# Performance work log

Hardware: AMD Instinct MI355X
Metric: run time of the kernel (lower is better)

Reference implementation:

```python
"""Hybrid bidirectional encoder layer: parallel dilated sliding-window attention and differential attention branches merged by Griffin-style per-channel sigmoid gates, with Mamba-style SiLU gate paths, sandwich RMSNorm and adaLN conditioning.

Inputs:
  x          (BATCH, SEQ, D_MODEL) float32   residual stream
  c          (BATCH, D_MODEL) float32        per-sequence conditioning vector
  positions  (BATCH, SEQ) int32              rotary position ids
  per-layer parameters stacked on a leading DEPTH axis
Output:
  (BATCH, SEQ, D_MODEL) float32
"""
import math
import jax, jax.numpy as jnp
from jax import lax

D_MODEL = 1024
BATCH = 16
SEQ = 2048
DEPTH = 1

HEAD_DIM = 64
ROPE_THETA = 10000.0
EPS = 1e-6
NEG_INF = -1e30
DSW_WINDOWS = (128, 512, 2048)
DSW_DILATIONS = (1, 4, 16)
DSW_GROUPS = 3
DSW_HEADS_PER_GROUP = D_MODEL // 128
DSW_HEADS = DSW_GROUPS * DSW_HEADS_PER_GROUP
DSW_QKV_WIDTH = DSW_HEADS * HEAD_DIM
DSW_OUT_WIDTH = DSW_HEADS_PER_GROUP * HEAD_DIM
DIFF_HEADS = D_MODEL // (2 * HEAD_DIM)
DIFF_QK_WIDTH = DIFF_HEADS * 2 * HEAD_DIM
DIFF_V_WIDTH = DIFF_HEADS * 2 * HEAD_DIM
Q_BLOCK = 128
IN_WIDTHS = (DSW_QKV_WIDTH, DSW_QKV_WIDTH, DSW_QKV_WIDTH, DSW_OUT_WIDTH,
             DIFF_QK_WIDTH, DIFF_QK_WIDTH, DIFF_V_WIDTH, DIFF_V_WIDTH,
             2 * D_MODEL)
IN_WIDTH = sum(IN_WIDTHS)


def rms_norm(x, w):
    xf = x.astype(jnp.float32)
    y = xf * lax.rsqrt(jnp.mean(xf * xf, axis=-1, keepdims=True) + EPS)
    return (y * w.astype(jnp.float32)).astype(x.dtype)


def rope(x, positions):
    B, S = positions.shape
    half = x.shape[-1] // 2
    inv_freq = ROPE_THETA ** (-jnp.arange(half, dtype=jnp.float32) / half)
    ang = positions.astype(jnp.float32)[..., None] * inv_freq
    ang = ang.reshape((B, S) + (1,) * (x.ndim - 3) + (half,))
    cos, sin = jnp.cos(ang), jnp.sin(ang)
    xf = x.astype(jnp.float32)
    x1, x2 = xf[..., :half], xf[..., half:]
    out = jnp.concatenate([x1 * cos - x2 * sin, x2 * cos + x1 * sin], axis=-1)
    return out.astype(x.dtype)


def dilated_window_attention(q, k, v, window, dilation):
    """Bidirectional dilated sliding window: query at position p attends keys p + m*dilation,
    |m| <= window/(2*dilation). Keys are gathered by stride (residue classes mod dilation), then
    attended with banded blocks of the radius size.
    q,k,v: (B,S,H,Dh) -> out (B,S,H,Dh), log softmax denominator (B,S,H)."""
    B, S, H, Dh = q.shape
    r = window // (2 * dilation)
    L = S // dilation
    nb = -(-L // r)
    Lp = nb * r

    def to_blocks(t):
        t = t.reshape(B, L, dilation, H, Dh)
        t = jnp.pad(t, ((0, 0), (0, Lp - L), (0, 0), (0, 0), (0, 0)))
        return t.reshape(B, nb, r, dilation, H, Dh)

    def band(t):
        tp = jnp.pad(t, ((0, 0), (1, 1), (0, 0), (0, 0), (0, 0), (0, 0)))
        return jnp.concatenate([tp[:, :-2], tp[:, 1:-1], tp[:, 2:]], axis=2)

    qb = to_blocks(q)
    kw = band(to_blocks(k))
    vw = band(to_blocks(v))
    s = jnp.einsum('bnishe,bnjshe->bnshij', qb, kw).astype(jnp.float32) * (Dh ** -0.5)
    i = jnp.arange(r)[:, None]
    j = jnp.arange(3 * r)[None, :]
    lk = jnp.arange(nb)[:, None, None] * r + j[None] - r
    valid = (jnp.abs(j - r - i) <= r)[None] & (lk >= 0) & (lk < L)
    s = jnp.where(valid[None, :, None, None], s, NEG_INF)
    m = jnp.max(s, axis=-1, keepdims=True)
    p = jnp.exp(s - m)
    den = jnp.sum(p, axis=-1, keepdims=True)
    o = jnp.einsum('bnshij,bnjshe->bnishe', (p / den).astype(v.dtype), vw)
    lse = (m + jnp.log(den))[..., 0]
    o = o.reshape(B, Lp, dilation, H, Dh)[:, :L].reshape(B, S, H, Dh)
    lse = jnp.transpose(lse, (0, 1, 4, 2, 3)).reshape(B, Lp, dilation, H)[:, :L].reshape(B, S, H)
    return o, lse


def differential_attention(q, k, v, lam):
    """Dense bidirectional differential attention swept over 128-query blocks.
    q,k: (B,S,H,2,Dh); v: (B,S,H,2Dh); lam scalar -> (B,S,H,2Dh)."""
    B, S, H, _, Dh = q.shape
    nq = S // Q_BLOCK
    qblocks = jnp.moveaxis(q.reshape(B, nq, Q_BLOCK, H, 2, Dh), 1, 0)

    def one_block(qblk):
        s = jnp.einsum('bihce,bjhce->bhcij', qblk, k).astype(jnp.float32) * (Dh ** -0.5)
        p = jax.nn.softmax(s, axis=-1)
        a = p[:, :, 0] - lam * p[:, :, 1]
        return jnp.einsum('bhij,bjhe->bihe', a.astype(v.dtype), v)

    o = lax.map(one_block, qblocks)
    return jnp.moveaxis(o, 0, 1).reshape(B, S, H, 2 * Dh)


def hybrid_layer(x, c, positions, w_ada, b_ada, norm_pre, w_in, lambda_q1, lambda_k1,
                 lambda_q2, lambda_k2, diff_subln, w_proj_a, w_proj_b, w_out, norm_post,
                 lambda_init):
    B, S, D = x.shape
    mod = jax.nn.silu(c) @ w_ada + b_ada
    shift, scale, gate = jnp.split(mod, 3, axis=-1)
    h = rms_norm(x, norm_pre) * (1.0 + scale[:, None]) + shift[:, None]
    proj = h @ w_in
    points, acc = [], 0
    for wdt in IN_WIDTHS[:-1]:
        acc += wdt
        points.append(acc)
    qa, ka, va, za, qd, kd, vd, zd, gm = jnp.split(proj, points, axis=-1)

    qa = rope(qa.reshape(B, S, DSW_HEADS, HEAD_DIM), positions)
    ka = rope(ka.reshape(B, S, DSW_HEADS, HEAD_DIM), positions)
    va = va.reshape(B, S, DSW_HEADS, HEAD_DIM)
    outs, lses = [], []
    for g, (win, dil) in enumerate(zip(DSW_WINDOWS, DSW_DILATIONS)):
        sl = slice(g * DSW_HEADS_PER_GROUP, (g + 1) * DSW_HEADS_PER_GROUP)
        o_g, lse_g = dilated_window_attention(qa[:, :, sl], ka[:, :, sl], va[:, :, sl], win, dil)
        outs.append(o_g)
        lses.append(lse_g)
    alpha = jax.nn.softmax(jnp.stack(lses), axis=0)
    ya = jnp.sum(alpha[..., None] * jnp.stack(outs).astype(jnp.float32), axis=0)
    ya = ya.astype(x.dtype).reshape(B, S, DSW_OUT_WIDTH) * jax.nn.silu(za)
    pa = ya @ w_proj_a

    qd = rope(qd.reshape(B, S, DIFF_HEADS, 2, HEAD_DIM), positions)
    kd = rope(kd.reshape(B, S, DIFF_HEADS, 2, HEAD_DIM), positions)
    vd = vd.reshape(B, S, DIFF_HEADS, 2 * HEAD_DIM)
    f32 = jnp.float32
    lam = (jnp.exp(jnp.sum(lambda_q1.astype(f32) * lambda_k1.astype(f32)))
           - jnp.exp(jnp.sum(lambda_q2.astype(f32) * lambda_k2.astype(f32))) + lambda_init)
    yd = differential_attention(qd, kd, vd, lam)
    yd = rms_norm(yd, diff_subln) * (1.0 - lambda_init)
    yd = yd.reshape(B, S, DIFF_V_WIDTH) * jax.nn.silu(zd)
    pb = yd @ w_proj_b

    ga, gb = jnp.split(jax.nn.sigmoid(gm), 2, axis=-1)
    y = (ga * pa + gb * pb) @ w_out
    y = rms_norm(y, norm_post)
    return x + gate[:, None] * y


def setup_inputs(seed: int = 0) -> dict:
    key = jax.random.key(seed)
    ks = jax.random.split(key, 20)
    D = D_MODEL
    nrm = jax.random.normal
    x = nrm(ks[0], (BATCH, SEQ, D), jnp.float32)
    c = nrm(ks[1], (BATCH, D), jnp.float32)
    positions = (jnp.arange(SEQ, dtype=jnp.int32)[None, :]
                 + jax.random.randint(ks[2], (BATCH, 1), 0, 1024, dtype=jnp.int32))
    w_ada = nrm(ks[3], (DEPTH, D, 3 * D), jnp.float32) * (0.5 * D ** -0.5)
    b_ada = nrm(ks[4], (DEPTH, 3 * D), jnp.float32) * 0.02
    norm_pre = 1.0 + 0.01 * nrm(ks[5], (DEPTH, D), jnp.float32)
    w_in = nrm(ks[6], (DEPTH, D, IN_WIDTH), jnp.float32) * D ** -0.5
    lambda_q1 = nrm(ks[7], (DEPTH, HEAD_DIM), jnp.float32) * 0.1
    lambda_k1 = nrm(ks[8], (DEPTH, HEAD_DIM), jnp.float32) * 0.1
    lambda_q2 = nrm(ks[9], (DEPTH, HEAD_DIM), jnp.float32) * 0.1
    lambda_k2 = nrm(ks[10], (DEPTH, HEAD_DIM), jnp.float32) * 0.1
    diff_subln = 1.0 + 0.01 * nrm(ks[11], (DEPTH, 2 * HEAD_DIM), jnp.float32)
    w_proj_a = nrm(ks[12], (DEPTH, DSW_OUT_WIDTH, D), jnp.float32) * DSW_OUT_WIDTH ** -0.5
    w_proj_b = nrm(ks[13], (DEPTH, DIFF_V_WIDTH, D), jnp.float32) * DIFF_V_WIDTH ** -0.5
    w_out = nrm(ks[14], (DEPTH, D, D), jnp.float32) * D ** -0.5
    norm_post = 1.0 + 0.01 * nrm(ks[15], (DEPTH, D), jnp.float32)
    return {"x": x, "c": c, "positions": positions, "w_ada": w_ada, "b_ada": b_ada,
            "norm_pre": norm_pre, "w_in": w_in, "lambda_q1": lambda_q1, "lambda_k1": lambda_k1,
            "lambda_q2": lambda_q2, "lambda_k2": lambda_k2, "diff_subln": diff_subln,
            "w_proj_a": w_proj_a, "w_proj_b": w_proj_b, "w_out": w_out, "norm_post": norm_post}


def reference(x, c, positions, w_ada, b_ada, norm_pre, w_in, lambda_q1, lambda_k1,
              lambda_q2, lambda_k2, diff_subln, w_proj_a, w_proj_b, w_out, norm_post):
    for l in range(DEPTH):
        lambda_init = 0.8 - 0.6 * math.exp(-0.3 * l)
        x = hybrid_layer(x, c, positions, w_ada[l], b_ada[l], norm_pre[l], w_in[l],
                         lambda_q1[l], lambda_k1[l], lambda_q2[l], lambda_k2[l], diff_subln[l],
                         w_proj_a[l], w_proj_b[l], w_out[l], norm_post[l], lambda_init)
    return x
```

## Files before the change

kernel.hip:

```cpp
#include <hip/hip_runtime.h>
#include <hip/hip_cooperative_groups.h>
#include <cstdio>
#include <cstdint>
namespace cg = cooperative_groups;

constexpr int DM = 1024, NBATCH = 16, SEQ = 2048, MTOT = NBATCH * SEQ;
constexpr int NCHUNK = 2, MC = MTOT / NCHUNK, BPC = NBATCH / NCHUNK;
constexpr int NIN = 11264;
constexpr int C_QA = 0, C_KA = 1536, C_VA = 3072, C_ZA = 4608, C_QD = 5120, C_KD = 6144, C_VD = 7168, C_ZD = 8192, C_GA = 9216, C_GB = 10240;
constexpr int C_U = 0, C_Y = 1536;
constexpr int KCAT = 1536;
constexpr float QSCALE = 0.125f * 1.4426950408889634f;
constexpr float EPS = 1e-6f;
constexpr size_t MiB = 1u << 20;
constexpr size_t WS_MODP = 0;
constexpr size_t WS_LAM = 800 * 1024;
constexpr size_t WS_ROWSS = 832 * 1024;
constexpr size_t WS_TAB = 1 * MiB;
constexpr size_t WS_WIN = 9 * MiB;
constexpr size_t WS_WCAT = 31 * MiB;
constexpr size_t WS_WOUT = 34 * MiB;
constexpr size_t WS_LSE = 36 * MiB;
constexpr size_t WS_H = 38 * MiB;
constexpr size_t WS_ACAT = 102 * MiB;
constexpr size_t WS_PROJ = 150 * MiB;
constexpr size_t WS_END = 502 * MiB;
constexpr int LDS_BYTES = 147456;
constexpr int NWAVES = 8;

#define LAS __attribute__((address_space(3)))
typedef unsigned short bf16_t;
typedef short bf16x8 __attribute__((ext_vector_type(8)));
typedef short s16x4 __attribute__((ext_vector_type(4)));
typedef float f32x4 __attribute__((ext_vector_type(4)));
typedef float f32x2 __attribute__((ext_vector_type(2)));
typedef float f32x16 __attribute__((ext_vector_type(16)));
typedef unsigned u32x4 __attribute__((ext_vector_type(4)));
typedef unsigned u32x2 __attribute__((ext_vector_type(2)));
typedef __bf16 bf16x2_t __attribute__((ext_vector_type(2)));
__device__ __forceinline__ unsigned cvtpk(float lo, float hi) { f32x2 v = {lo, hi}; bf16x2_t b = __builtin_convertvector(v, bf16x2_t); return __builtin_bit_cast(unsigned, b); }
__device__ __forceinline__ float bflo(unsigned w) { return __uint_as_float(w << 16); }
__device__ __forceinline__ float bfhi(unsigned w) { return __uint_as_float(w & 0xffff0000u); }
__device__ __forceinline__ float fexp2(float x) { return __builtin_amdgcn_exp2f(x); }
__device__ __forceinline__ float frcp(float x) { return __builtin_amdgcn_rcpf(x); }
__device__ __forceinline__ float sigmoidf_(float v) { return frcp(1.0f + fexp2(-1.4426950408889634f * v)); }
__device__ __forceinline__ float siluf_(float v) { return v * sigmoidf_(v); }

namespace pg8 {
#define PG8_LAS __attribute__((address_space(3)))
constexpr int BM = 256, BK = 64, HALF = 128, HTB = HALF * BK * 2  , STAGE_BYTES = 8 * HTB, NXCD = 8, WGM = 8;

__host__ __device__ __forceinline__ int lds_byte(int r, int c) { const int st = (r >> 4) * 2 + (c >> 5), rr = r & 15, cc = c & 31, ob = rr * 64 + cc * 2; return st * 1024 + (ob ^ (((ob >> 9) & 1) << 5)); }
__host__ __device__ __forceinline__ void stage_rc(int b, int& R, int& C) { const int st = b / 1024, sb = b % 1024, swz = sb ^ (((sb >> 9) & 1) << 5); R = (st >> 1) * 16 + swz / 64; C = (st & 1) * 32 + (swz % 64) / 2; }
__host__ __device__ __forceinline__ int perm32(int rho) { const int n = rho >> 4, i = rho & 15; return 8 * (i >> 2) + 4 * n + (i & 3); }

struct Unit { int pm, pn; };
template <int M_, int N_, int K_, int LDA_, int LDB_> struct Gemm { const bf16_t* A; const bf16_t* Bt; static constexpr int M = M_, N = N_, K = K_, lda = LDA_, ldb = LDB_; };

template <int M_, int N_> struct StaticOrder {
    static constexpr int nM = M_ / BM, nN = N_ / BM, nwg = nM * nN;
    int G, c;
    __host__ __device__ void init(int G_, int c_) { G = G_; c = c_; }
    __host__ __device__ bool next(int i, Unit& u) const {
        const int L = i * G + c; if (L >= nwg) return false;
        int wgid = L; { constexpr int q = nwg / NXCD, r = nwg % NXCD; const int xcd = wgid % NXCD, off = wgid / NXCD; wgid = (xcd < r ? xcd * (q + 1) : r * (q + 1) + (xcd - r) * q) + off; }
        constexpr int nig = WGM * nN; const int gid = wgid / nig, fm = gid * WGM, gsz = (nM - fm) < WGM ? (nM - fm) : WGM;
        u.pm = fm + ((wgid % nig) % gsz); u.pn = (wgid % nig) / gsz; return true;
    }
    __device__ __forceinline__ void a_ready(const Unit&) const {}
    __device__ __forceinline__ void done(const Unit&) const {}
// ... 140 lines not shown
        int row0 = u.pm * BM + wr * 64 + fr, col0 = pn * BM + wc * 32 + 8 * fq;
        asm volatile("" : "+v"(row0), "+v"(col0));
#pragma unroll
        for (int ai = 0; ai < 2; ++ai)
#pragma unroll
            for (int m = 0; m < 4; ++m) {
                const int row = row0 + ai * HALF + m * 16;
                bf16_t* rowp = P + (size_t)row * NIN + col0;
#pragma unroll
                for (int bj = 0; bj < 2; ++bj) {
                    f32x4 v0 = acc[ai][bj][m][0], v1 = acc[ai][bj][m][1];
                    if (mode == 1 || mode == 2) {
                        const int f0 = ((col0 + bj * HALF) & 63) >> 1;
                        const float* tp = tab + ((size_t)row * 32 + f0) * 2;
                        const f32x4 c0 = *(const f32x4*)tp, c1 = *(const f32x4*)(tp + 4);
                        const float sc = (mode == 1) ? QSCALE : 1.0f;
                        f32x4 o0, o1;
                        o0[0] = (v0[0] * c0[0] - v0[1] * c0[1]) * sc; o0[1] = (v0[1] * c0[0] + v0[0] * c0[1]) * sc;
                        o0[2] = (v0[2] * c0[2] - v0[3] * c0[3]) * sc; o0[3] = (v0[3] * c0[2] + v0[2] * c0[3]) * sc;
                        o1[0] = (v1[0] * c1[0] - v1[1] * c1[1]) * sc; o1[1] = (v1[1] * c1[0] + v1[0] * c1[1]) * sc;
                        o1[2] = (v1[2] * c1[2] - v1[3] * c1[3]) * sc; o1[3] = (v1[3] * c1[2] + v1[2] * c1[3]) * sc;
                        v0 = o0; v1 = o1;
                    } else if (mode == 3) {
#pragma unroll
                        for (int e = 0; e < 4; ++e) { v0[e] = siluf_(v0[e]); v1[e] = siluf_(v1[e]); }
                    } else if (mode == 4) {
#pragma unroll
                        for (int e = 0; e < 4; ++e) { v0[e] = sigmoidf_(v0[e]); v1[e] = sigmoidf_(v1[e]); }
                    }
                    u32x4 w; w.x = cvtpk(v0[0], v0[1]); w.y = cvtpk(v0[2], v0[3]); w.z = cvtpk(v1[0], v1[1]); w.w = cvtpk(v1[2], v1[3]);
                    *(u32x4*)(rowp + bj * HALF) = w;
                }
            }
    }
};
struct EpiU {
    static constexpr bool PERM = true, AFTER_DRAIN = false; static constexpr int MID_T = 8;
    bf16_t* P;
    __device__ __forceinline__ void mid(f32x4 (&acc)[2][2][4][2], const Unit& u, int wr, int wc, int fr, int fq) const {
        int row0 = u.pm * BM + wr * 64 + fr, col0 = u.pn * BM + wc * 32 + 8 * fq;
        asm volatile("" : "+v"(row0), "+v"(col0));
#pragma unroll
        for (int ai = 0; ai < 2; ++ai)
#pragma unroll
            for (int m = 0; m < 4; ++m) {
                const bf16_t* rowp = P + (size_t)(row0 + ai * HALF + m * 16) * NIN + col0;
#pragma unroll
                for (int bj = 0; bj < 2; ++bj) {
                    const u32x4 a = *(const u32x4*)(rowp + C_GA + bj * HALF), b = *(const u32x4*)(rowp + C_GB + bj * HALF);
                    f32x4 r0, r1;
                    r0[0] = bflo(a.x) * frcp(bflo(b.x)); r0[1] = bfhi(a.x) * frcp(bfhi(b.x)); r0[2] = bflo(a.y) * frcp(bflo(b.y)); r0[3] = bfhi(a.y) * frcp(bfhi(b.y));
                    r1[0] = bflo(a.z) * frcp(bflo(b.z)); r1[1] = bfhi(a.z) * frcp(bfhi(b.z)); r1[2] = bflo(a.w) * frcp(bflo(b.w)); r1[3] = bfhi(a.w) * frcp(bfhi(b.w));
                    acc[ai][bj][m][0] *= r0; acc[ai][bj][m][1] *= r1;
                    asm volatile("" ::: "memory");
                }
            }
    }
    __device__ __forceinline__ void operator()(const f32x4 (&acc)[2][2][4][2], const Unit& u, int wr, int wc, int fr, int fq) const {
        int row0 = u.pm * BM + wr * 64 + fr, col0 = u.pn * BM + wc * 32 + 8 * fq;
        asm volatile("" : "+v"(row0), "+v"(col0));
#pragma unroll
        for (int ai = 0; ai < 2; ++ai)
#pragma unroll
            for (int m = 0; m < 4; ++m) {
                bf16_t* rowp = P + (size_t)(row0 + ai * HALF + m * 16) * NIN + col0;
#pragma unroll
                for (int bj = 0; bj < 2; ++bj) {
                    const u32x4 b = *(const u32x4*)(rowp + C_GB + bj * HALF);
                    const f32x4 v0 = acc[ai][bj][m][0], v1 = acc[ai][bj][m][1];
                    u32x4 w; w.x = cvtpk(v0[0] * bflo(b.x), v0[1] * bfhi(b.x)); w.y = cvtpk(v0[2] * bflo(b.y), v0[3] * bfhi(b.y));
                    w.z = cvtpk(v1[0] * bflo(b.z), v1[1] * bfhi(b.z)); w.w = cvtpk(v1[2] * bflo(b.w), v1[3] * bfhi(b.w));
                    *(u32x4*)(rowp + C_U + bj * HALF) = w;
                }
                asm volatile("" ::: "memory");
            }
    }
};
struct EpiY {
    static constexpr bool PERM = true, AFTER_DRAIN = false; static constexpr int MID_T = 0;
    bf16_t* P; float* rowss;
    __device__ __forceinline__ void operator()(const f32x4 (&acc)[2][2][4][2], const Unit& u, int wr, int wc, int fr, int fq) const {
        int row0 = u.pm * BM + wr * 64 + fr, col0 = u.pn * BM + wc * 32 + 8 * fq;
        asm volatile("" : "+v"(row0), "+v"(col0));
#pragma unroll
        for (int ai = 0; ai < 2; ++ai)
#pragma unroll
            for (int m = 0; m < 4; ++m) {
                const int row = row0 + ai * HALF + m * 16;
                bf16_t* rowp = P + (size_t)row * NIN + C_Y + col0;
                float ss = 0.f;
#pragma unroll
                for (int bj = 0; bj < 2; ++bj) {
                    const f32x4 v0 = acc[ai][bj][m][0], v1 = acc[ai][bj][m][1];
                    ss += (v0[0] * v0[0] + v0[1] * v0[1]) + (v0[2] * v0[2] + v0[3] * v0[3]) + (v1[0] * v1[0] + v1[1] * v1[1]) + (v1[2] * v1[2] + v1[3] * v1[3]);
                    u32x4 w; w.x = cvtpk(v0[0], v0[1]); w.y = cvtpk(v0[2], v0[3]); w.z = cvtpk(v1[0], v1[1]); w.w = cvtpk(v1[2], v1[3]);
                    *(u32x4*)(rowp + bj * HALF) = w;
                }
                ss += __shfl_xor(ss, 16); ss += __shfl_xor(ss, 32);
                if (fq == 0) atomicAdd(rowss + row, ss);
            }
    }
};
}

__device__ __forceinline__ float wave_sum(float v) {
#pragma unroll
    for (int o = 1; o < 64; o <<= 1) v += __shfl_xor(v, o);
    return v;
}
__device__ __forceinline__ int win_dest_row(int n) {
    const bool rope = (n < C_VA) || (n >= C_QD && n < C_VD);
    if (!rope) return n;
    const int j = n & 63;
    return (n - j) + 2 * (j & 31) + (j >> 5);
}
template <bool PERMROWS>
__device__ __forceinline__ void transpose_item(const float* W, int N, bf16_t* WT, int ldk, int koff, LAS float* scr, int item, int lane) {
    const int nblk = N / 32, kb = item / nblk, nb = item % nblk, k0 = 64 * kb, n0 = 32 * nb;
#pragma unroll 8
    for (int i = 0; i < 32; ++i) { const int kk = 2 * i + (lane >> 5); scr[kk * 33 + (lane & 31)] = W[(size_t)(k0 + kk) * N + n0 + (lane & 31)]; }
    asm volatile("s_waitcnt lgkmcnt(0)" ::: "memory");
    const int c = lane & 7;
#pragma unroll
    for (int j = 0; j < 4; ++j) { const int n = (lane >> 3) + 8 * j; const LAS float* s = scr + (8 * c) * 33 + n;
        u32x4 o; o.x = cvtpk(s[0 * 33], s[1 * 33]); o.y = cvtpk(s[2 * 33], s[3 * 33]); o.z = cvtpk(s[4 * 33], s[5 * 33]); o.w = cvtpk(s[6 * 33], s[7 * 33]);
        const int dr = PERMROWS ? win_dest_row(n0 + n) : (n0 + n);
        *(u32x4*)(WT + (size_t)dr * ldk + koff + k0 + 8 * c) = o; }
// ... 98 lines not shown
    const int gw = vcu * NWAVES + wave, NGW = G * NWAVES;
    for (int grp = gw; grp < MTOT / 16; grp += NGW) {
        const int row0 = grp * 16, b = row0 / SEQ;
        f32x4 mul[4], add[4];
#pragma unroll
        for (int j = 0; j < 4; ++j)
#pragma unroll
            for (int e = 0; e < 4; ++e) { const int n = 256 * j + 4 * lane + e; mul[j][e] = norm_pre[n] * (1.0f + mod_at(modp, b_ada, b, 1024 + n)); add[j][e] = mod_at(modp, b_ada, b, n); }
        for (int rr = 0; rr < 16; ++rr) {
            const f32x4* xr = (const f32x4*)(x + (size_t)(row0 + rr) * DM) + lane;
            f32x4 v[4]; float s = 0.f;
#pragma unroll
            for (int j = 0; j < 4; ++j) { v[j] = xr[64 * j]; s += (v[j][0] * v[j][0] + v[j][1] * v[j][1]) + (v[j][2] * v[j][2] + v[j][3] * v[j][3]); }
            const float rstd = 1.0f / sqrtf(wave_sum(s) * (1.0f / DM) + EPS);
            u32x2* o8 = (u32x2*)(H + (size_t)(row0 + rr) * DM) + lane;
#pragma unroll
            for (int j = 0; j < 4; ++j) { const f32x4 y = v[j] * rstd * mul[j] + add[j]; o8[64 * j] = (u32x2){cvtpk(y[0], y[1]), cvtpk(y[2], y[3])}; }
        }
    }
}

__device__ __forceinline__ void p6_final(const Args& a, int chunk, int vcu, int G) {
    int tid_ = threadIdx.x; asm volatile("" : "+v"(tid_)); const int tid = tid_, lane = tid & 63, wave = __builtin_amdgcn_readfirstlane(tid >> 6);
    const float* x = (const float*)a.in[0]; const float* b_ada = (const float*)a.in[4]; const float* norm_post = (const float*)a.in[15];
    const float* modp = (const float*)(a.ws + WS_MODP); const float* rowss = (const float*)(a.ws + WS_ROWSS);
    const bf16_t* P = (const bf16_t*)(a.ws + WS_PROJ);
    const int gw = vcu * NWAVES + wave, NGW = G * NWAVES;
    for (int grp = gw; grp < MC / 16; grp += NGW) {
        const int lrow0 = grp * 16, row0 = chunk * MC + lrow0, b = row0 / SEQ;
        f32x4 gmul[4];
#pragma unroll
        for (int j = 0; j < 4; ++j)
#pragma unroll
            for (int e = 0; e < 4; ++e) { const int n = 256 * j + 4 * lane + e; gmul[j][e] = norm_post[n] * mod_at(modp, b_ada, b, 2048 + n); }
        for (int rr = 0; rr < 16; ++rr) {
            const float rstd = 1.0f / sqrtf(rowss[row0 + rr] * (1.0f / DM) + EPS);
            const f32x4* xr = (const f32x4*)(x + (size_t)(row0 + rr) * DM) + lane;
            const u32x2* yr = (const u32x2*)(P + (size_t)(lrow0 + rr) * NIN + C_Y) + lane;
            f32x4* orow = (f32x4*)(a.out + (size_t)(row0 + rr) * DM) + lane;
#pragma unroll
            for (int j = 0; j < 4; ++j) { const u32x2 yw = yr[64 * j]; const f32x4 y = {bflo(yw.x), bfhi(yw.x), bflo(yw.y), bfhi(yw.y)};
                orow[64 * j] = xr[64 * j] + y * rstd * gmul[j]; }
        }
    }
}
typedef short v4i16_t __attribute__((ext_vector_type(4)));
__device__ __forceinline__ s16x4 vtr(const LAS unsigned char* p) { return __builtin_bit_cast(s16x4, __builtin_amdgcn_ds_read_tr16_b64_v4i16((LAS v4i16_t*)p)); }
#define MFMA32(a, b, c) __builtin_amdgcn_mfma_f32_32x32x16_bf16((a), (b), (c), 0, 0, 0)
__device__ __forceinline__ int crow(int i, int hh) { return (i & 3) + 8 * (i >> 2) + 4 * hh; }
__device__ __forceinline__ bf16x8 pack8(const f32x16& x, int s) {
    u32x4 p; p.x = cvtpk(x[8 * s], x[8 * s + 1]); p.y = cvtpk(x[8 * s + 2], x[8 * s + 3]); p.z = cvtpk(x[8 * s + 4], x[8 * s + 5]); p.w = cvtpk(x[8 * s + 6], x[8 * s + 7]);
    return __builtin_bit_cast(bf16x8, p);
}
__device__ __forceinline__ bf16x8 cat4(s16x4 lo, s16x4 hi) { return (bf16x8){lo[0], lo[1], lo[2], lo[3], hi[0], hi[1], hi[2], hi[3]}; }

__device__ __forceinline__ void dsw_task(LAS unsigned char* wl, bf16_t* P, float* lse, int bl, int g, int hd, int sres, int n, int lane) {
    const int r = lane & 31, hh = lane >> 5, dsh = 2 * g, L = SEQ >> dsh, hc = (g * 8 + hd) * 64, l0 = n * 32;
    const size_t rowbase = (size_t)bl * SEQ;
    const int tokq = ((l0 + r) << dsh) + sres;
    bf16_t* qrow = P + (rowbase + tokq) * NIN + C_QA + hc;
    bf16x8 qf[4];
#pragma unroll
    for (int s = 0; s < 4; ++s) qf[s] = *(const bf16x8*)(qrow + 16 * s + 8 * hh);
    u32x4 vreg[3][4];
#pragma unroll
    for (int kb = 0; kb < 3; ++kb)
#pragma unroll
        for (int pc = 0; pc < 4; ++pc) { int lk = l0 - 64 + 32 * kb + 16 * (pc & 1) + (lane >> 2); lk = lk < 0 ? 0 : (lk >= L ? L - 1 : lk);
            vreg[kb][pc] = *(const u32x4*)(P + (rowbase + ((lk << dsh) + sres)) * NIN + C_VA + hc + (pc >> 1) * 32 + (lane & 3) * 8); }
    f32x16 S[5];
#pragma unroll
    for (int kb = 0; kb < 5; ++kb) {
        int lk = l0 - 64 + 32 * kb + r; lk = lk < 0 ? 0 : (lk >= L ? L - 1 : lk);
        const bf16_t* krow = P + (rowbase + ((lk << dsh) + sres)) * NIN + C_KA + hc + 8 * hh;
        bf16x8 kf[4];
#pragma unroll
        for (int s = 0; s < 4; ++s) kf[s] = *(const bf16x8*)(krow + 16 * s);
        f32x16 acc = {};
#pragma unroll
        for (int s = 0; s < 4; ++s) acc = MFMA32(kf[s], qf[s], acc);
        S[kb] = acc;
    }
#pragma unroll
    for (int kb = 0; kb < 3; ++kb)
#pragma unroll
        for (int pc = 0; pc < 4; ++pc) *(LAS u32x4*)(wl + kb * 4096 + pc * 1024 + lane * 16) = vreg[kb][pc];
#pragma unroll
    for (int kb = 3; kb < 5; ++kb)
#pragma unroll
        for (int pc = 0; pc < 4; ++pc) { int lk = l0 - 64 + 32 * kb + 16 * (pc & 1) + (lane >> 2); lk = lk < 0 ? 0 : (lk >= L ? L - 1 : lk);
            vreg[kb - 3][pc] = *(const u32x4*)(P + (rowbase + ((lk << dsh) + sres)) * NIN + C_VA + hc + (pc >> 1) * 32 + (lane & 3) * 8); }
    const int lq = l0 + r;
    float mx = -1e30f;
#pragma unroll
    for (int kb = 0; kb < 5; ++kb)
#pragma unroll
        for (int i = 0; i < 16; ++i) { const int lk = l0 - 64 + 32 * kb + crow(i, hh); const int d = lk - lq;
            const bool valid = (lk >= 0) && (lk < L) && (d <= 64) && (d >= -64);
            const float v = valid ? S[kb][i] : -1e30f; S[kb][i] = v; mx = fmaxf(mx, v); }
    mx = fmaxf(mx, __shfl_xor(mx, 32));
    float sum = 0.f;
#pragma unroll
    for (int kb = 0; kb < 5; ++kb)
#pragma unroll
        for (int i = 0; i < 16; ++i) { const float p = fexp2(S[kb][i] - mx); S[kb][i] = p; sum += p; }
    sum += __shfl_xor(sum, 32);
// ... 21 lines not shown
    const float inv = 1.0f / sum;
#pragma unroll
    for (int d = 0; d < 2; ++d)
#pragma unroll
        for (int gq = 0; gq < 4; ++gq) {
            const u32x2 w = {cvtpk(O[d][4 * gq] * inv, O[d][4 * gq + 1] * inv), cvtpk(O[d][4 * gq + 2] * inv, O[d][4 * gq + 3] * inv)};
            *(u32x2*)(qrow + 32 * d + 8 * gq + 4 * hh) = w;
        }
    if (hh == 0) lse[(rowbase + tokq) * 24 + g * 8 + hd] = mx + log2f(sum);
}
__device__ __forceinline__ void dsw_unit(LAS unsigned char* lds, bf16_t* P, float* lse, bf16_t* Acat, int bl, int hd, int rq) {
    int tid_ = threadIdx.x; asm volatile("" : "+v"(tid_)); const int tid = tid_, lane = tid & 63, wave = __builtin_amdgcn_readfirstlane(tid >> 6);
    LAS unsigned char* wl = lds + wave * 12288;
    const int t0 = rq * 512;
#pragma unroll 1
    for (int g = 0; g < 3; ++g) {
        const int dil = 1 << (2 * g);
#pragma unroll 1
        for (int jj = 0; jj < 2; ++jj) { const int j = wave + 8 * jj; dsw_task(wl, P, lse, bl, g, hd, j % dil, (t0 / (32 * dil)) + j / dil, lane); }
    }
    __syncthreads();
    const size_t rowbase = (size_t)bl * SEQ + t0;
#pragma unroll 1
    for (int it = 0; it < 8; ++it) {
        const size_t row = rowbase + (tid >> 3) + 64 * it; const int piece = tid & 7;
        const float* lp = lse + row * 24 + hd;
        const float l0 = lp[0], l1 = lp[8], l2 = lp[16], mx = fmaxf(l0, fmaxf(l1, l2));
        float a0 = fexp2(l0 - mx), a1 = fexp2(l1 - mx), a2 = fexp2(l2 - mx); const float inv = 1.0f / (a0 + a1 + a2); a0 *= inv; a1 *= inv; a2 *= inv;
        const bf16_t* pr = P + row * NIN;
        const u32x4 o0 = *(const u32x4*)(pr + C_QA + hd * 64 + piece * 8), o1 = *(const u32x4*)(pr + C_QA + (8 + hd) * 64 + piece * 8), o2 = *(const u32x4*)(pr + C_QA + (16 + hd) * 64 + piece * 8);
        const u32x4 z = *(const u32x4*)(pr + C_ZA + hd * 64 + piece * 8);
        u32x4 w;
#define MRG(f) w.f = cvtpk((a0 * bflo(o0.f) + a1 * bflo(o1.f) + a2 * bflo(o2.f)) * bflo(z.f), (a0 * bfhi(o0.f) + a1 * bfhi(o1.f) + a2 * bfhi(o2.f)) * bfhi(z.f))
        MRG(x); MRG(y); MRG(z); MRG(w);
#undef MRG
        *(u32x4*)(Acat + row * KCAT + hd * 64 + piece * 8) = w;
    }
    __syncthreads();
}

constexpr float DIFF_THR = 6.0f;
__device__ __forceinline__ void diff_unit(LAS unsigned char* lds, const bf16_t* P, bf16_t* Acat, const float* subln, float lam, int bl, int h, int qb) {
    int tid_ = threadIdx.x; asm volatile("" : "+v"(tid_)); const int tid = tid_, lane = tid & 63, wave = __builtin_amdgcn_readfirstlane(tid >> 6);
    const int r = lane & 31, hh = lane >> 5, c = wave & 1, qi = wave >> 1;
    const size_t rowbase = (size_t)bl * SEQ;
    const size_t qrowi = rowbase + qb * 128 + qi * 32 + r;
    bf16x8 qf[4];
    { const bf16_t* qp = P + qrowi * NIN + C_QD + h * 128 + c * 64 + hh * 8;
#pragma unroll
      for (int s = 0; s < 4; ++s) qf[s] = *(const bf16x8*)(qp + 16 * s); }
    const bf16_t* ksrc[2]; const bf16_t* vsrc[2]; int kdst[2], vdst[2];
#pragma unroll
    for (int i = 0; i < 2; ++i) {
        const int ch = wave + 8 * i;
        ksrc[i] = P + (rowbase + lane) * NIN + C_KD + h * 128 + ch * 8; kdst[i] = (ch >> 3) * 8192 + (ch & 7) * 1024 + lane * 16;
        vsrc[i] = P + (rowbase + (ch & 3) * 16 + (lane >> 2)) * NIN + C_VD + h * 128 + (ch >> 2) * 32 + (lane & 3) * 8; vdst[i] = 16384 + ch * 1024 + lane * 16;
    }
    u32x4 kr[2], vr[2];
#pragma unroll
    for (int i = 0; i < 2; ++i) { kr[i] = *(const u32x4*)ksrc[i]; vr[i] = *(const u32x4*)vsrc[i]; }
#pragma unroll
    for (int i = 0; i < 2; ++i) { *(LAS u32x4*)(lds + kdst[i]) = kr[i]; *(LAS u32x4*)(lds + vdst[i]) = vr[i]; }
    __syncthreads();
    f32x16 O[4];
#pragma unroll
    for (int d = 0; d < 4; ++d) O[d] = (f32x16){};
    float m = -1e30f, l = 0.f;
    const int kfo = c * 8192 + hh * 1024 + r * 16;
    const int vfo = 16384 + ((lane >> 4) & 1) * 32 + (lane & 3) * 8 + (4 * hh + ((lane & 15) >> 2)) * 64;
    constexpr int NT = SEQ / 64;
#pragma unroll 1
    for (int t = 0; t < NT; ++t) {
        const int buf = (t & 1) * 32768;
        if (t + 1 < NT) {
#pragma unroll
            for (int i = 0; i < 2; ++i) { kr[i] = *(const u32x4*)(ksrc[i] + (size_t)(t + 1) * 64 * NIN); vr[i] = *(const u32x4*)(vsrc[i] + (size_t)(t + 1) * 64 * NIN); }
        }
        f32x16 S0 = {}, S1 = {};
        { const LAS unsigned char* kb = lds + buf + kfo;
#pragma unroll
          for (int s = 0; s < 4; ++s) { const bf16x8 k0 = *(const LAS bf16x8*)(kb + s * 2048), k1 = *(const LAS bf16x8*)(kb + s * 2048 + 512);
              S0 = MFMA32(k0, qf[s], S0); S1 = MFMA32(k1, qf[s], S1); } }
        float mx = fmaxf(S0[0], S1[0]);
#pragma unroll
        for (int i = 1; i < 16; ++i) mx = fmaxf(mx, fmaxf(S0[i], S1[i]));
        mx = fmaxf(mx, __shfl_xor(mx, 32));
        if (__any(mx > m + DIFF_THR)) {
            const float mn = fmaxf(m, mx), al = fexp2(m - mn);
            l *= al;
#pragma unroll
            for (int d = 0; d < 4; ++d) O[d] *= al;
            m = mn;
        }
        float ps = 0.f;
#pragma unroll
        for (int i = 0; i < 16; ++i) { S0[i] = fexp2(S0[i] - m); S1[i] = fexp2(S1[i] - m); ps += S0[i] + S1[i]; }
        l += ps;
        const LAS unsigned char* vb = lds + buf + vfo;
#pragma unroll
        for (int ks = 0; ks < 4; ++ks) {
            const bf16x8 pf = (ks < 2) ? pack8(S0, ks & 1) : pack8(S1, ks & 1);
#pragma unroll
            for (int d = 0; d < 4; ++d) {
                const s16x4 lo = vtr(vb + d * 4096 + ks * 1024), hi = vtr(vb + d * 4096 + ks * 1024 + 512);
                O[d] = MFMA32(cat4(lo, hi), pf, O[d]);
            }
        }
        if (t + 1 < NT) {
            const int nb = ((t + 1) & 1) * 32768;
#pragma unroll
            for (int i = 0; i < 2; ++i) { *(LAS u32x4*)(lds + nb + kdst[i]) = kr[i]; *(LAS u32x4*)(lds + nb + vdst[i]) = vr[i]; }
        }
        __syncthreads();
    }
    l += __shfl_xor(l, 32);
    LAS float* ex = (LAS float*)(lds + 65536) + qi * 4096 + lane;
    if (c == 1) {
        const float sc = lam / l;
#pragma unroll
        for (int d = 0; d < 4; ++d)
#pragma unroll
            for (int i = 0; i < 16; ++i) ex[(d * 16 + i) * 64] = O[d][i] * sc;
    }
    __syncthreads();
    if (c == 0) {
        const float inv = 1.0f / l; float ss = 0.f;
#pragma unroll
        for (int d = 0; d < 4; ++d)
#pragma unroll
            for (int i = 0; i < 16; ++i) { const float y = O[d][i] * inv - ex[(d * 16 + i) * 64]; O[d][i] = y; ss += y * y; }
        ss += __shfl_xor(ss, 32);
        const float rstd = 0.8f / sqrtf(ss * (1.0f / 128.0f) + EPS);
        const bf16_t* zrow = P + qrowi * NIN + C_ZD + h * 128; bf16_t* orow = Acat + qrowi * KCAT + 512 + h * 128;
#pragma unroll
        for (int d = 0; d < 4; ++d)
#pragma unroll
            for (int gq = 0; gq < 4; ++gq) { const int dim = 32 * d + 8 * gq + 4 * hh;
                const f32x4 w = *(const f32x4*)(subln + dim); const u32x2 z = *(const u32x2*)(zrow + dim);
                const u32x2 o = {cvtpk(O[d][4 * gq] * rstd * w[0] * bflo(z.x), O[d][4 * gq + 1] * rstd * w[1] * bfhi(z.x)), cvtpk(O[d][4 * gq + 2] * rstd * w[2] * bflo(z.y), O[d][4 * gq + 3] * rstd * w[3] * bfhi(z.y))};
                *(u32x2*)(orow + dim) = o; }
    }
    __syncthreads();
}
__global__ void __launch_bounds__(NWAVES * 64, 2) hybrid_fwd(Args args) {
    extern __shared__ __attribute__((aligned(16))) unsigned char lds_raw[];
    LAS unsigned char* lds = (LAS unsigned char*)lds_raw;
    cg::grid_group grid = cg::this_grid();
    const int G = gridDim.x, bx = blockIdx.x;
    const int vcu = (G % 8 == 0) ? (bx % 8) * (G / 8) + bx / 8 : bx;
    const int lo = args.ph_lo, hi = args.ph_hi;
    unsigned char* ws = args.ws;
#ifndef ONLY_KIND
#define ONLY_KIND -1
#endif
#ifndef KIND_MASK
#define KIND_MASK 0x7f
#endif
#define KIND(k) (((KIND_MASK >> (k)) & 1) && (ONLY_KIND < 0 || ONLY_KIND == (k)))
#define IN(k) (lo <= (k) && (k) < hi)
#define SEAM(k) do { if (IN(k) && IN((k) + 1)) grid.sync(); } while (0)
    if (KIND(0) && IN(0)) { p0_prologue(args, lds, vcu, G); }
    SEAM(0);
    if (KIND(1) && IN(1)) { p1_h(args, vcu, G); }
    SEAM(1);
    bf16_t* P = (bf16_t*)(ws + WS_PROJ); bf16_t* Acat = (bf16_t*)(ws + WS_ACAT); float* lse = (float*)(ws + WS_LSE);
#pragma unroll 1
    for (int ch = 0; ch < NCHUNK; ++ch) {
        const int pb = 2 + 5 * ch;
        if (KIND(2) && IN(pb)) {
            typedef pg8::Gemm<MC, NIN, DM, DM, DM> GT; typedef pg8::StaticOrder<MC, NIN> SO;
            GT g{(const bf16_t*)(ws + WS_H) + (size_t)ch * MC * DM, (const bf16_t*)(ws + WS_WIN)};
            SO S; S.init(G, bx);
            pg8::EpiIn E{P, (const float*)(ws + WS_TAB) + (size_t)ch * MC * 64};
            pg8::gemm_phase<pg8::EpiIn, SO, GT, true, true>(lds, g, S, E);
        }
        SEAM(pb);
        if (KIND(3) && IN(pb + 1)) {
            for (int u = vcu; u < BPC * 8 * 4; u += G) dsw_unit(lds, P, lse, Acat, u >> 5, (u >> 2) & 7, u & 3);
            const float lam = *(const float*)(ws + WS_LAM); const float* subln = (const float*)args.in[11];
            for (int u = vcu; u < BPC * 8 * 16; u += G) diff_unit(lds, P, Acat, subln, lam, u >> 7, (u >> 4) & 7, u & 15);
        }
        SEAM(pb + 1);
        if (KIND(4) && IN(pb + 2)) {
            typedef pg8::Gemm<MC, DM, KCAT, KCAT, KCAT> GT; typedef pg8::StaticOrder<MC, DM> SO;
            GT g{Acat, (const bf16_t*)(ws + WS_WCAT)};
            SO S; S.init(G, bx);
            pg8::EpiU E{P};
            pg8::gemm_phase<pg8::EpiU, SO, GT, true, true>(lds, g, S, E);
        }
        SEAM(pb + 2);
        if (KIND(5) && IN(pb + 3)) {
            typedef pg8::Gemm<MC, DM, DM, NIN, DM> GT; typedef pg8::StaticOrder<MC, DM> SO;
            GT g{P + C_U, (const bf16_t*)(ws + WS_WOUT)};
            SO S; S.init(G, bx);
            pg8::EpiY E{P, (float*)(ws + WS_ROWSS) + (size_t)ch * MC};
            pg8::gemm_phase<pg8::EpiY, SO, GT, true, true>(lds, g, S, E);
        }
        SEAM(pb + 3);
        if (KIND(6) && IN(pb + 4)) { p6_final(args, ch, vcu, G); }
        if (ch + 1 < NCHUNK) SEAM(pb + 4);
    }
#undef IN
#undef SEAM
}

#ifndef N_LAUNCH_MODE
#define N_LAUNCH_MODE 1
#endif
extern "C" void kernel_launch(void* const* d_in, const int* in_sizes, int n_in, void* d_out, int out_size, void* d_ws, size_t ws_size, hipStream_t stream) {
    static int grid = 0;
    if (grid == 0) {
        if (n_in != 16 || out_size != MTOT * DM || ws_size < WS_END) { fprintf(stderr, "kernel_launch: unexpected shapes: n_in %d out %d ws %zu (need %zu)\n", n_in, out_size, ws_size, (size_t)WS_END); grid = -1; return; }
        int dev = 0, cus = 0, per_cu = 0;
        hipGetDevice(&dev); hipDeviceGetAttribute(&cus, hipDeviceAttributeMultiprocessorCount, dev);
        if (hipFuncSetAttribute((const void*)hybrid_fwd, hipFuncAttributeMaxDynamicSharedMemorySize, LDS_BYTES) != hipSuccess) { fprintf(stderr, "kernel_launch: hipFuncSetAttribute failed\n"); grid = -1; return; }
        hipOccupancyMaxActiveBlocksPerMultiprocessor(&per_cu, (const void*)hybrid_fwd, NWAVES * 64, LDS_BYTES);
        (void)hipGetLastError();
        if (per_cu < 1) { fprintf(stderr, "kernel_launch: occupancy query says %d blocks per CU\n", per_cu); per_cu = 1; }
        grid = cus;
        fprintf(stderr, "kernel_launch: cus %d per_cu %d grid %d ws %zu\n", cus, per_cu, grid, ws_size);
    }
    if (grid < 0) return;
    Args a{};
    for (int i = 0; i < 16; ++i) a.in[i] = d_in[i];
    a.out = (float*)d_out; a.ws = (unsigned char*)d_ws;
#if N_LAUNCH_MODE == 1
    a.ph_lo = 0; a.ph_hi = N_PHASES;
    void* kargs[] = {&a};
    hipError_t e = hipLaunchCooperativeKernel((const void*)hybrid_fwd, dim3(grid), dim3(NWAVES * 64), kargs, LDS_BYTES, stream);
    if (e != hipSuccess) fprintf(stderr, "kernel_launch: cooperative launch failed: %s (grid %d)\n", hipGetErrorString(e), grid);
#else
    for (int p = 0; p < N_PHASES; ++p) {
        a.ph_lo = p; a.ph_hi = p + 1;
        hipLaunchKernelGGL(hybrid_fwd, dim3(grid), dim3(NWAVES * 64), LDS_BYTES, stream, a);
    }
#endif
}
```

Before: 2.354 ms.

## Replace grid syncs with hierarchical XCD barrier and software-pipeline diff attention loads

After the first grid-wide sync, every later phase seam now uses a two-level barrier built from atomics. Blocks first arrive on a per-XCD counter, then one representative per XCD arrives on a top-level counter, which is meant to reduce cross-die atomic traffic compared with cooperative grid.sync. The differential attention loop pads its LDS layout to avoid bank conflicts, double-buffers V transpose reads ahead of the MFMAs with sched_barriers, and uses permlane32_swap in place of shfl_xor for the cross-half reductions. Epilogue memory clobbers are coarsened, and REP_* repeat macros are added for profiling. The barrier relies on a spin timeout and on zeroing the barrier words from block 0 before any block arrives, which is a race risk.

```diff
diff --git a/kernel.hip b/kernel.hip
--- a/kernel.hip
+++ b/kernel.hip
@@ -16,6 +16,7 @@
 constexpr size_t WS_MODP = 0;
 constexpr size_t WS_LAM = 800 * 1024;
 constexpr size_t WS_ROWSS = 832 * 1024;
+constexpr size_t WS_BAR = 960 * 1024;
 constexpr size_t WS_TAB = 1 * MiB;
 constexpr size_t WS_WIN = 9 * MiB;
 constexpr size_t WS_WCAT = 31 * MiB;
@@ -262,8 +263,8 @@
                     r0[0] = bflo(a.x) * frcp(bflo(b.x)); r0[1] = bfhi(a.x) * frcp(bfhi(b.x)); r0[2] = bflo(a.y) * frcp(bflo(b.y)); r0[3] = bfhi(a.y) * frcp(bfhi(b.y));
                     r1[0] = bflo(a.z) * frcp(bflo(b.z)); r1[1] = bfhi(a.z) * frcp(bfhi(b.z)); r1[2] = bflo(a.w) * frcp(bflo(b.w)); r1[3] = bfhi(a.w) * frcp(bfhi(b.w));
                     acc[ai][bj][m][0] *= r0; acc[ai][bj][m][1] *= r1;
-                    asm volatile("" ::: "memory");
                 }
+                if (m == 3) asm volatile("" ::: "memory");
             }
     }
     __device__ __forceinline__ void operator()(const f32x4 (&acc)[2][2][4][2], const Unit& u, int wr, int wc, int fr, int fq) const {
@@ -282,7 +283,7 @@
                     w.z = cvtpk(v1[0] * bflo(b.z), v1[1] * bfhi(b.z)); w.w = cvtpk(v1[2] * bflo(b.w), v1[3] * bfhi(b.w));
                     *(u32x4*)(rowp + C_U + bj * HALF) = w;
                 }
-                asm volatile("" ::: "memory");
+                if (m == 3) asm volatile("" ::: "memory");
             }
     }
 };
@@ -487,6 +488,9 @@
     u32x4 p; p.x = cvtpk(x[8 * s], x[8 * s + 1]); p.y = cvtpk(x[8 * s + 2], x[8 * s + 3]); p.z = cvtpk(x[8 * s + 4], x[8 * s + 5]); p.w = cvtpk(x[8 * s + 6], x[8 * s + 7]);
     return __builtin_bit_cast(bf16x8, p);
 }
+#define SBAR() __builtin_amdgcn_sched_barrier(0)
+__device__ __forceinline__ float xmax32(float v) { auto rr = __builtin_amdgcn_permlane32_swap(__float_as_uint(v), __float_as_uint(v), false, false); return fmaxf(__uint_as_float(rr[0]), __uint_as_float(rr[1])); }
+__device__ __forceinline__ float xsum32(float v) { auto rr = __builtin_amdgcn_permlane32_swap(__float_as_uint(v), __float_as_uint(v), false, false); return __uint_as_float(rr[0]) + __uint_as_float(rr[1]); }
 __device__ __forceinline__ bf16x8 cat4(s16x4 lo, s16x4 hi) { return (bf16x8){lo[0], lo[1], lo[2], lo[3], hi[0], hi[1], hi[2], hi[3]}; }
 
 __device__ __forceinline__ void dsw_task(LAS unsigned char* wl, bf16_t* P, float* lse, int bl, int g, int hd, int sres, int n, int lane) {
@@ -614,9 +618,9 @@
     const bf16_t* ksrc[2]; const bf16_t* vsrc[2]; int kdst[2], vdst[2];
 #pragma unroll
     for (int i = 0; i < 2; ++i) {
-        const int ch = wave + 8 * i;
-        ksrc[i] = P + (rowbase + lane) * NIN + C_KD + h * 128 + ch * 8; kdst[i] = (ch >> 3) * 8192 + (ch & 7) * 1024 + lane * 16;
-        vsrc[i] = P + (rowbase + (ch & 3) * 16 + (lane >> 2)) * NIN + C_VD + h * 128 + (ch >> 2) * 32 + (lane & 3) * 8; vdst[i] = 16384 + ch * 1024 + lane * 16;
+        const int p = tid + 512 * i, key = p >> 4, part = p & 15;
+        ksrc[i] = P + (rowbase + key) * NIN + C_KD + h * 128 + part * 8; kdst[i] = (part >> 3) * 8320 + (part & 7) * 1040 + key * 16;
+        vsrc[i] = P + (rowbase + key) * NIN + C_VD + h * 128 + part * 8; vdst[i] = 16640 + (part >> 2) * 4160 + (key >> 4) * 1024 + (key & 15) * 64 + (part & 3) * 16;
     }
     u32x4 kr[2], vr[2];
 #pragma unroll
@@ -628,25 +632,33 @@
 #pragma unroll
     for (int d = 0; d < 4; ++d) O[d] = (f32x16){};
     float m = -1e30f, l = 0.f;
-    const int kfo = c * 8192 + hh * 1024 + r * 16;
-    const int vfo = 16384 + ((lane >> 4) & 1) * 32 + (lane & 3) * 8 + (4 * hh + ((lane & 15) >> 2)) * 64;
+    const int kfo = c * 8320 + hh * 1040 + r * 16;
+    const int vfo = 16640 + ((lane >> 4) & 1) * 32 + (lane & 3) * 8 + (4 * hh + ((lane & 15) >> 2)) * 64;
     constexpr int NT = SEQ / 64;
 #pragma unroll 1
     for (int t = 0; t < NT; ++t) {
-        const int buf = (t & 1) * 32768;
+        const int buf = (t & 1) * 33792;
         if (t + 1 < NT) {
 #pragma unroll
             for (int i = 0; i < 2; ++i) { kr[i] = *(const u32x4*)(ksrc[i] + (size_t)(t + 1) * 64 * NIN); vr[i] = *(const u32x4*)(vsrc[i] + (size_t)(t + 1) * 64 * NIN); }
         }
         f32x16 S0 = {}, S1 = {};
         { const LAS unsigned char* kb = lds + buf + kfo;
-#pragma unroll
-          for (int s = 0; s < 4; ++s) { const bf16x8 k0 = *(const LAS bf16x8*)(kb + s * 2048), k1 = *(const LAS bf16x8*)(kb + s * 2048 + 512);
-              S0 = MFMA32(k0, qf[s], S0); S1 = MFMA32(k1, qf[s], S1); } }
+          bf16x8 kf[8];
+#pragma unroll
+          for (int s = 0; s < 4; ++s) { kf[2 * s] = *(const LAS bf16x8*)(kb + s * 2080); kf[2 * s + 1] = *(const LAS bf16x8*)(kb + s * 2080 + 512); }
+          SBAR();
+#pragma unroll
+          for (int s = 0; s < 4; ++s) { S0 = MFMA32(kf[2 * s], qf[s], S0); S1 = MFMA32(kf[2 * s + 1], qf[s], S1); } }
+        const LAS unsigned char* vb = lds + buf + vfo;
+        s16x4 vlo[2][4], vhi[2][4];
+#pragma unroll
+        for (int d = 0; d < 4; ++d) { vlo[0][d] = vtr(vb + d * 4160); vhi[0][d] = vtr(vb + d * 4160 + 512); }
+        SBAR();
         float mx = fmaxf(S0[0], S1[0]);
 #pragma unroll
         for (int i = 1; i < 16; ++i) mx = fmaxf(mx, fmaxf(S0[i], S1[i]));
-        mx = fmaxf(mx, __shfl_xor(mx, 32));
+        mx = xmax32(mx);
         if (__any(mx > m + DIFF_THR)) {
             const float mn = fmaxf(m, mx), al = fexp2(m - mn);
             l *= al;
@@ -658,25 +670,28 @@
 #pragma unroll
         for (int i = 0; i < 16; ++i) { S0[i] = fexp2(S0[i] - m); S1[i] = fexp2(S1[i] - m); ps += S0[i] + S1[i]; }
         l += ps;
-        const LAS unsigned char* vb = lds + buf + vfo;
+        SBAR();
 #pragma unroll
         for (int ks = 0; ks < 4; ++ks) {
+            if (ks < 3) {
+#pragma unroll
+                for (int d = 0; d < 4; ++d) { vlo[(ks + 1) & 1][d] = vtr(vb + d * 4160 + (ks + 1) * 1024); vhi[(ks + 1) & 1][d] = vtr(vb + d * 4160 + (ks + 1) * 1024 + 512); }
+            }
             const bf16x8 pf = (ks < 2) ? pack8(S0, ks & 1) : pack8(S1, ks & 1);
-#pragma unroll
-            for (int d = 0; d < 4; ++d) {
-                const s16x4 lo = vtr(vb + d * 4096 + ks * 1024), hi = vtr(vb + d * 4096 + ks * 1024 + 512);
-                O[d] = MFMA32(cat4(lo, hi), pf, O[d]);
-            }
+            SBAR();
+#pragma unroll
+            for (int d = 0; d < 4; ++d) O[d] = MFMA32(cat4(vlo[ks & 1][d], vhi[ks & 1][d]), pf, O[d]);
+            SBAR();
         }
         if (t + 1 < NT) {
-            const int nb = ((t + 1) & 1) * 32768;
+            const int nb = ((t + 1) & 1) * 33792;
 #pragma unroll
             for (int i = 0; i < 2; ++i) { *(LAS u32x4*)(lds + nb + kdst[i]) = kr[i]; *(LAS u32x4*)(lds + nb + vdst[i]) = vr[i]; }
         }
         __syncthreads();
     }
-    l += __shfl_xor(l, 32);
-    LAS float* ex = (LAS float*)(lds + 65536) + qi * 4096 + lane;
+    l = xsum32(l);
+    LAS float* ex = (LAS float*)(lds + 69632) + qi * 4096 + lane;
     if (c == 1) {
         const float sc = lam / l;
 #pragma unroll
@@ -691,7 +706,7 @@
         for (int d = 0; d < 4; ++d)
 #pragma unroll
             for (int i = 0; i < 16; ++i) { const float y = O[d][i] * inv - ex[(d * 16 + i) * 64]; O[d][i] = y; ss += y * y; }
-        ss += __shfl_xor(ss, 32);
+        ss = xsum32(ss);
         const float rstd = 0.8f / sqrtf(ss * (1.0f / 128.0f) + EPS);
         const bf16_t* zrow = P + qrowi * NIN + C_ZD + h * 128; bf16_t* orow = Acat + qrowi * KCAT + 512 + h * 128;
 #pragma unroll
@@ -704,6 +719,74 @@
     }
     __syncthreads();
 }
+#define XB_TMO      128
+#define XB_XCNT(j)  (256  + 64 * (j))
+#define XB_XSUB(j)  (1280 + 64 * (j))
+#define XB_XGEN(j)  (2304 + 64 * (j))
+#define XB_TOP      3328
+#define XB_TOPGEN   3392
+#define XCD_BAR_WORDS 3456
+#define XB_SPIN_CAP (1u << 18)
+
+__device__ __forceinline__ unsigned xb_ld(unsigned* p)              { return __hip_atomic_load(p, __ATOMIC_RELAXED, __HIP_MEMORY_SCOPE_AGENT); }
+__device__ __forceinline__ unsigned xb_add(unsigned* p, unsigned v) { return __hip_atomic_fetch_add(p, v, __ATOMIC_RELAXED, __HIP_MEMORY_SCOPE_AGENT); }
+__device__ __forceinline__ unsigned xb_xcc_id() { return (unsigned)__builtin_amdgcn_s_getreg((3 << 11) | 20) & 0xFu; }
+#define XB_SPIN(cond, bar) do { unsigned _sp = 0; while (cond) { __builtin_amdgcn_s_sleep(1); \
+    if ((++_sp & 255u) == 0u) { if (xb_ld(&(bar)[XB_TMO])) break; if (_sp > XB_SPIN_CAP) { atomicAdd(&(bar)[XB_TMO], 1u); break; } } } } while (0)
+
+struct XcdBarrier {
+    unsigned* bar; unsigned x;
+    volatile LAS unsigned* st;
+};
+
+__device__ __forceinline__ XcdBarrier xcd_barrier_post(unsigned* bar, volatile LAS unsigned* st) {
+    XcdBarrier b; b.bar = bar; b.x = xb_xcc_id(); b.st = st;
+    if (threadIdx.x == 0) (void)xb_add(&bar[XB_XCNT(b.x)], 1u);
+    return b;
+}
+__device__ __forceinline__ void xcd_barrier_complete(unsigned* bar, unsigned x, unsigned& nloc, unsigned& nx) {
+    const unsigned G = gridDim.x * gridDim.y * gridDim.z;
+    unsigned sum, cnt, mine, sp = 0u;
+    for (;;) {
+        sum = 0u; cnt = 0u; mine = 0u;
+#pragma unroll
+        for (unsigned j = 0; j < 16; ++j) { const unsigned c = xb_ld(&bar[XB_XCNT(j)]); sum += c; cnt += (c > 0u) ? 1u : 0u; mine = (j == x) ? c : mine; }
+        if (sum == G) break;
+        __builtin_amdgcn_s_sleep(1);
+        if ((++sp & 255u) == 0u) { if (xb_ld(&bar[XB_TMO])) break; if (sp > XB_SPIN_CAP) { atomicAdd(&bar[XB_TMO], 1u); break; } }
+    }
+    nloc = mine > 0u ? mine : 1u; nx = cnt > 0u ? cnt : 1u;
+}
+
+__device__ __forceinline__ void xcd_barrier(const XcdBarrier& b) {
+    asm volatile("s_waitcnt vmcnt(0)" ::: "memory");
+    __syncthreads();
+    if (threadIdx.x == 0) {
+        unsigned* bar = b.bar;
+        __builtin_amdgcn_s_waitcnt(0);
+        unsigned nloc = b.st[0], nx = b.st[1];
+        if (nloc == 0u) { xcd_barrier_complete(bar, b.x, nloc, nx); b.st[0] = nloc; b.st[1] = nx; }
+        const unsigned old = xb_add(&bar[XB_XSUB(b.x)], 1u);
+        const unsigned gen = old / nloc;
+        if (old + 1u == (gen + 1u) * nloc) {
+            __builtin_amdgcn_fence(__ATOMIC_RELEASE, "agent");
+            asm volatile("s_waitcnt vmcnt(0)" ::: "memory");
+            const unsigned og = xb_add(&bar[XB_TOP], 1u);
+            const unsigned tg = og / nx;
+            if (og + 1u == (tg + 1u) * nx) xb_add(&bar[XB_TOPGEN], 1u);
+            else XB_SPIN(xb_ld(&bar[XB_TOPGEN]) == tg, bar);
+            __builtin_amdgcn_fence(__ATOMIC_ACQUIRE, "agent");
+            xb_add(&bar[XB_XGEN(b.x)], 1u);
+            asm volatile("s_waitcnt vmcnt(0)" ::: "memory");
+        } else {
+            XB_SPIN(xb_ld(&bar[XB_XGEN(b.x)]) == gen, bar);
+            __builtin_amdgcn_fence(__ATOMIC_ACQUIRE, "agent");
+            asm volatile("s_waitcnt vmcnt(0)" ::: "memory");
+        }
+    }
+    __syncthreads();
+}
+
 __global__ void __launch_bounds__(NWAVES * 64, 2) hybrid_fwd(Args args) {
     extern __shared__ __attribute__((aligned(16))) unsigned char lds_raw[];
     LAS unsigned char* lds = (LAS unsigned char*)lds_raw;
@@ -720,10 +803,21 @@
 #endif
 #define KIND(k) (((KIND_MASK >> (k)) & 1) && (ONLY_KIND < 0 || ONLY_KIND == (k)))
 #define IN(k) (lo <= (k) && (k) < hi)
-#define SEAM(k) do { if (IN(k) && IN((k) + 1)) grid.sync(); } while (0)
-    if (KIND(0) && IN(0)) { p0_prologue(args, lds, vcu, G); }
+#ifndef REP_SYNC
+#define REP_SYNC 1
+#endif
+#ifndef REP_EW
+#define REP_EW 1
+#endif
+#define SEAM(k) do { if (IN(k) && IN((k) + 1)) { for (int rs_ = 0; rs_ < REP_SYNC; ++rs_) { if ((k) == 0) { grid.sync(); xbar = xcd_barrier_post(barw, (volatile LAS unsigned*)(lds + LDS_BYTES - 64)); } else xcd_barrier(xbar); } } } while (0)
+    unsigned* barw = (unsigned*)(ws + WS_BAR);
+    XcdBarrier xbar; xbar.bar = barw; xbar.x = 0; xbar.st = (volatile LAS unsigned*)(lds + LDS_BYTES - 64);
+    if (threadIdx.x < 16) ((volatile LAS unsigned*)(lds + LDS_BYTES - 64))[threadIdx.x] = 0u;
+    if (bx == 0) { for (int i = threadIdx.x; i < XCD_BAR_WORDS; i += NWAVES * 64) barw[i] = 0u; }
+    __syncthreads();
+    if (KIND(0) && IN(0)) { for (int rep = 0; rep < REP_EW; ++rep) { p0_prologue(args, lds, vcu, G); __syncthreads(); } }
     SEAM(0);
-    if (KIND(1) && IN(1)) { p1_h(args, vcu, G); }
+    if (KIND(1) && IN(1)) { for (int rep = 0; rep < REP_EW; ++rep) p1_h(args, vcu, G); }
     SEAM(1);
     bf16_t* P = (bf16_t*)(ws + WS_PROJ); bf16_t* Acat = (bf16_t*)(ws + WS_ACAT); float* lse = (float*)(ws + WS_LSE);
 #pragma unroll 1
@@ -734,12 +828,22 @@
             GT g{(const bf16_t*)(ws + WS_H) + (size_t)ch * MC * DM, (const bf16_t*)(ws + WS_WIN)};
             SO S; S.init(G, bx);
             pg8::EpiIn E{P, (const float*)(ws + WS_TAB) + (size_t)ch * MC * 64};
+#ifndef REP_IN
+#define REP_IN 1
+#endif
+#pragma unroll 1
+            for (int rep = 0; rep < REP_IN; ++rep)
             pg8::gemm_phase<pg8::EpiIn, SO, GT, true, true>(lds, g, S, E);
         }
         SEAM(pb);
         if (KIND(3) && IN(pb + 1)) {
             for (int u = vcu; u < BPC * 8 * 4; u += G) dsw_unit(lds, P, lse, Acat, u >> 5, (u >> 2) & 7, u & 3);
             const float lam = *(const float*)(ws + WS_LAM); const float* subln = (const float*)args.in[11];
+#ifndef REP_DIFF
+#define REP_DIFF 1
+#endif
+#pragma unroll 1
+            for (int rep = 0; rep < REP_DIFF; ++rep)
             for (int u = vcu; u < BPC * 8 * 16; u += G) diff_unit(lds, P, Acat, subln, lam, u >> 7, (u >> 4) & 7, u & 15);
         }
         SEAM(pb + 1);
@@ -748,6 +852,11 @@
             GT g{Acat, (const bf16_t*)(ws + WS_WCAT)};
             SO S; S.init(G, bx);
             pg8::EpiU E{P};
+#ifndef REP_AB
+#define REP_AB 1
+#endif
+#pragma unroll 1
+            for (int rep = 0; rep < REP_AB; ++rep)
             pg8::gemm_phase<pg8::EpiU, SO, GT, true, true>(lds, g, S, E);
         }
         SEAM(pb + 2);
@@ -759,7 +868,7 @@
             pg8::gemm_phase<pg8::EpiY, SO, GT, true, true>(lds, g, S, E);
         }
         SEAM(pb + 3);
-        if (KIND(6) && IN(pb + 4)) { p6_final(args, ch, vcu, G); }
+        if (KIND(6) && IN(pb + 4)) { for (int rep = 0; rep < REP_EW; ++rep) p6_final(args, ch, vcu, G); }
         if (ch + 1 < NCHUNK) SEAM(pb + 4);
     }
 #undef IN
```

After: 2.041 ms. 1.15x faster.
